# Kernel tuning notes

Measured on AMD Instinct MI355X. Metric: run time of the kernel, lower is better.

The kernel has to match this reference:

```python
"""Hybrid decoder layer stack: parallel MLA + RWKV-7 token mixers merged by per-channel sigmoid gates,
squared-ReLU channel mixer, Gemma-3n-style gated per-layer input embeddings, final RMSNorm.

Inputs:
  x          (BATCH, SEQ, D_MODEL) float32   residual stream
  p          (DEPTH, BATCH, SEQ, 256) float32 per-layer input embeddings
  positions  (BATCH, SEQ) int32              absolute token positions (rotary)
  + per-layer parameters stacked along a leading DEPTH axis, and a final norm gain.
Output:
  (BATCH, SEQ, D_MODEL)
"""
import jax, jax.numpy as jnp
from jax import lax

D_MODEL = 1024
BATCH = 4
SEQ = 8192
DEPTH = 1

MLA_HEADS = 8
QK_NOPE_DIM = 64
QK_ROPE_DIM = 32
QK_HEAD_DIM = QK_NOPE_DIM + QK_ROPE_DIM
V_HEAD_DIM = 64
Q_LORA_RANK = 384
KV_LORA_RANK = 256
ROPE_THETA = 10000.0
Q_BLOCK = 128
RWKV_HEADS = 8
RWKV_HEAD_DIM = 64
RWKV_DIM = RWKV_HEADS * RWKV_HEAD_DIM
DECAY_LORA = 64
AAA_LORA = 64
GATE_LORA = 128
GN_EPS = RWKV_HEAD_DIM * 1e-5
MLA_COLS = Q_LORA_RANK + KV_LORA_RANK + QK_ROPE_DIM
RWKV_COLS = 3 * RWKV_DIM + DECAY_LORA + AAA_LORA + GATE_LORA
GATE_COLS = 2 * D_MODEL
IN_COLS = MLA_COLS + RWKV_COLS + GATE_COLS
D_FF = 4 * D_MODEL
PLE_DIM = 256
RMS_EPS = 1e-6


def rmsnorm(x, g):
    xf = x.astype(jnp.float32)
    y = xf * lax.rsqrt(jnp.mean(xf * xf, axis=-1, keepdims=True) + RMS_EPS)
    return (y * g.astype(jnp.float32)).astype(x.dtype)


def rope_tables(positions):
    half = QK_ROPE_DIM // 2
    inv_freq = ROPE_THETA ** (-jnp.arange(half, dtype=jnp.float32) / half)
    ang = positions.astype(jnp.float32)[..., None] * inv_freq
    return jnp.cos(ang), jnp.sin(ang)


def apply_rope(x, cos, sin):
    xf = x.astype(jnp.float32)
    x1, x2 = jnp.split(xf, 2, axis=-1)
    out = jnp.concatenate([x1 * cos - x2 * sin, x2 * cos + x1 * sin], axis=-1)
    return out.astype(x.dtype)


def causal_block_attention(q, k, v, scale):
    """q,k: (B,S,H,Dqk), v: (B,S,H,Dv). Sweeps 128-query blocks over the causal key prefix."""
    S = q.shape[1]
    outs = []
    for blk in range(S // Q_BLOCK):
        q0 = blk * Q_BLOCK
        kend = q0 + Q_BLOCK
        qb = q[:, q0:kend]
        s = jnp.einsum('bqhd,bkhd->bhqk', qb, k[:, :kend]).astype(jnp.float32) * scale
        mask = jnp.arange(kend)[None, :] <= (q0 + jnp.arange(Q_BLOCK))[:, None]
        s = jnp.where(mask, s, jnp.float32(-1e30))
        prob = jax.nn.softmax(s, axis=-1).astype(v.dtype)
        outs.append(jnp.einsum('bhqk,bkhd->bqhd', prob, v[:, :kend]))
    return jnp.concatenate(outs, axis=1)


def mla_branch(z, cos, sin, g_q_a, w_uq, g_kv_a, w_ukv, w_o_mla):
    B, S, _ = z.shape
    c_q, c_kv, k_pe = jnp.split(z, [Q_LORA_RANK, Q_LORA_RANK + KV_LORA_RANK], axis=-1)
    q = (rmsnorm(c_q, g_q_a) @ w_uq).reshape(B, S, MLA_HEADS, QK_HEAD_DIM)
    q_nope, q_pe = jnp.split(q, [QK_NOPE_DIM], axis=-1)
    q_pe = apply_rope(q_pe, cos[:, :, None, :], sin[:, :, None, :])
    kv = (rmsnorm(c_kv, g_kv_a) @ w_ukv).reshape(B, S, MLA_HEADS, QK_NOPE_DIM + V_HEAD_DIM)
    k_nope, v = jnp.split(kv, [QK_NOPE_DIM], axis=-1)
    k_pe = apply_rope(k_pe, cos, sin)
    qh = jnp.concatenate([q_nope, q_pe], axis=-1)
    kh = jnp.concatenate([k_nope, jnp.broadcast_to(k_pe[:, :, None, :], (B, S, MLA_HEADS, QK_ROPE_DIM))], axis=-1)
    o = causal_block_attention(qh, kh, v, QK_HEAD_DIM ** -0.5)
    return o.reshape(B, S, MLA_HEADS * V_HEAD_DIM) @ w_o_mla


def token_shift(z, mu):
    prev = jnp.pad(z, ((0, 0), (1, 0), (0, 0)))[:, :-1]
    return z + (prev - z) * mu


def wkv7_scan(r, decay, k, v, a_vec, b_vec):
    """All inputs (B,S,H,N) float32. State (B,H,Nv,Nk):
    S_t = S_{t-1} diag(decay_t) + (S_{t-1} a_t) b_t^T + v_t k_t^T ;  y_t = S_t r_t"""
    B, S, H, N = r.shape

    def step(state, inp):
        r_t, d_t, k_t, v_t, a_t, b_t = inp
        sa = jnp.einsum('bhvk,bhk->bhv', state, a_t)
        state = (state * d_t[:, :, None, :] + sa[..., None] * b_t[:, :, None, :]
                 + v_t[..., None] * k_t[:, :, None, :])
        return state, jnp.einsum('bhvk,bhk->bhv', state, r_t)

    xs = tuple(jnp.moveaxis(t, 1, 0) for t in (r, decay, k, v, a_vec, b_vec))
    _, ys = lax.scan(step, jnp.zeros((B, H, N, N), jnp.float32), xs)
    return jnp.moveaxis(ys, 0, 1)


def rwkv7_branch(z, mu_rwkv, w0, w2, a0, a2, g2, k_k, k_a, r_k, ln_x_w, ln_x_b, w_o_rwkv):
    B, S, _ = z.shape
    f32 = jnp.float32
    z = token_shift(z, mu_rwkv)
    r, k, v, w_lo, a_lo, g_lo = jnp.split(
        z, [RWKV_DIM, 2 * RWKV_DIM, 3 * RWKV_DIM, 3 * RWKV_DIM + DECAY_LORA,
            3 * RWKV_DIM + DECAY_LORA + AAA_LORA], axis=-1)
    w_log = -jax.nn.softplus(-(w0.astype(f32) + (jnp.tanh(w_lo) @ w2).astype(f32))) - 0.5
    decay = jnp.exp(-jnp.exp(w_log))
    a = jax.nn.sigmoid(a0.astype(f32) + (a_lo @ a2).astype(f32))
    g = jax.nn.sigmoid(g_lo) @ g2
    hs = (B, S, RWKV_HEADS, RWKV_HEAD_DIM)
    r = r.astype(f32).reshape(hs)
    k = k.astype(f32)
    v = v.astype(f32).reshape(hs)
    kk = (k * k_k.astype(f32)).reshape(hs)
    kk = kk / jnp.maximum(jnp.linalg.norm(kk, axis=-1, keepdims=True), 1e-12)
    k = (k * (1.0 + (a - 1.0) * k_a.astype(f32))).reshape(hs)
    a = a.reshape(hs)
    decay = decay.reshape(hs)
    y = wkv7_scan(r, decay, k, v, -kk, kk * a)
    mean = jnp.mean(y, axis=-1, keepdims=True)
    var = jnp.mean(jnp.square(y - mean), axis=-1, keepdims=True)
    y = ((y - mean) * lax.rsqrt(var + GN_EPS)).reshape(B, S, RWKV_DIM)
    y = y * ln_x_w.astype(f32) + ln_x_b.astype(f32)
    bonus = jnp.sum(r * k * r_k.astype(f32), axis=-1, keepdims=True) * v
    y = (y + bonus.reshape(B, S, RWKV_DIM)).astype(z.dtype) * g
    return y @ w_o_rwkv


def setup_inputs(seed: int = 0) -> dict:
    key = jax.random.key(seed)
    ks = jax.random.split(key, 40)
    f32 = jnp.float32
    L = DEPTH

    def nrm(k, shape, fan_in):
        return jax.random.normal(k, shape, f32) * (fan_in ** -0.5)

    def gain(k, shape):
        return 1.0 + 0.02 * jax.random.normal(k, shape, f32)

    H, N = RWKV_HEADS, RWKV_HEAD_DIM
    return {
        "x": jax.random.normal(ks[0], (BATCH, SEQ, D_MODEL), f32),
        "p": jax.random.normal(ks[1], (DEPTH, BATCH, SEQ, PLE_DIM), f32),
        "positions": (jax.random.randint(ks[2], (BATCH, 1), 0, 1024, jnp.int32)
                      + jnp.arange(SEQ, dtype=jnp.int32)[None, :]),
        "g_mix": gain(ks[3], (L, D_MODEL)),
        "w_in": nrm(ks[4], (L, D_MODEL, IN_COLS), D_MODEL),
        "g_q_a": gain(ks[5], (L, Q_LORA_RANK)),
        "w_uq": nrm(ks[6], (L, Q_LORA_RANK, MLA_HEADS * QK_HEAD_DIM), Q_LORA_RANK),
        "g_kv_a": gain(ks[7], (L, KV_LORA_RANK)),
        "w_ukv": nrm(ks[8], (L, KV_LORA_RANK, MLA_HEADS * (QK_NOPE_DIM + V_HEAD_DIM)), KV_LORA_RANK),
        "w_o_mla": nrm(ks[9], (L, MLA_HEADS * V_HEAD_DIM, D_MODEL), MLA_HEADS * V_HEAD_DIM),
        "mu_rwkv": jax.random.uniform(ks[10], (L, RWKV_COLS), f32),
        "w0": jax.random.uniform(ks[11], (L, RWKV_DIM), f32, -6.5, -1.5),
        "w2": nrm(ks[12], (L, DECAY_LORA, RWKV_DIM), DECAY_LORA),
        "a0": 0.1 * jax.random.normal(ks[13], (L, RWKV_DIM), f32),
        "a2": nrm(ks[14], (L, AAA_LORA, RWKV_DIM), AAA_LORA),
        "g2": nrm(ks[15], (L, GATE_LORA, RWKV_DIM), GATE_LORA),
        "k_k": 0.85 + 0.02 * jax.random.normal(ks[16], (L, RWKV_DIM), f32),
        "k_a": gain(ks[17], (L, RWKV_DIM)),
        "r_k": 0.1 * jax.random.normal(ks[18], (L, H, N), f32),
        "ln_x_w": gain(ks[19], (L, RWKV_DIM)),
        "ln_x_b": 0.02 * jax.random.normal(ks[20], (L, RWKV_DIM), f32),
        "w_o_rwkv": nrm(ks[21], (L, RWKV_DIM, D_MODEL), RWKV_DIM),
        "w_out": nrm(ks[22], (L, D_MODEL, D_MODEL), D_MODEL),
        "g_ffn": gain(ks[23], (L, D_MODEL)),
        "w_ffn_up": nrm(ks[24], (L, D_MODEL, D_FF), D_MODEL),
        "w_ffn_down": nrm(ks[25], (L, D_FF, D_MODEL), D_FF),
        "g_ple": gain(ks[26], (L, D_MODEL)),
        "w_ple_gate": nrm(ks[27], (L, D_MODEL, D_MODEL), D_MODEL),
        "w_ple_proj": nrm(ks[28], (L, PLE_DIM, D_MODEL), PLE_DIM),
        "g_final": gain(ks[29], (D_MODEL,)),
    }


def reference(x, p, positions, g_mix, w_in, g_q_a, w_uq, g_kv_a, w_ukv, w_o_mla,
              mu_rwkv, w0, w2, a0, a2, g2, k_k, k_a, r_k, ln_x_w, ln_x_b, w_o_rwkv,
              w_out, g_ffn, w_ffn_up, w_ffn_down, g_ple, w_ple_gate, w_ple_proj, g_final):
    cos, sin = rope_tables(positions)
    for i in range(DEPTH):
        h = rmsnorm(x, g_mix[i])
        z = h @ w_in[i]
        z_mla, z_rwkv, z_gate = jnp.split(z, [MLA_COLS, MLA_COLS + RWKV_COLS], axis=-1)
        y_a = mla_branch(z_mla, cos, sin, g_q_a[i], w_uq[i], g_kv_a[i], w_ukv[i], w_o_mla[i])
        y_b = rwkv7_branch(z_rwkv, mu_rwkv[i], w0[i], w2[i], a0[i], a2[i], g2[i], k_k[i], k_a[i],
                           r_k[i], ln_x_w[i], ln_x_b[i], w_o_rwkv[i])
        gate = jax.nn.sigmoid(z_gate)
        gate_a, gate_b = jnp.split(gate, 2, axis=-1)
        x = x + (gate_a * y_a + gate_b * y_b) @ w_out[i]
        h = rmsnorm(x, g_ffn[i])
        x = x + jnp.square(jax.nn.relu(h @ w_ffn_up[i])) @ w_ffn_down[i]
        ple_gate = jax.nn.sigmoid(rmsnorm(x, g_ple[i]) @ w_ple_gate[i])
        x = x + ple_gate * (p[i] @ w_ple_proj[i])
    return rmsnorm(x, g_final)
```

## Files before the change

### kernel.hip

```cpp
#include <hip/hip_runtime.h>
#include <hip/hip_cooperative_groups.h>
#include <stdint.h>
#include <stdio.h>
namespace cg = cooperative_groups;

#ifndef MK_MULTI
#define MK_MULTI 0
#endif

typedef unsigned short bf16_t;
typedef short bf16x8 __attribute__((ext_vector_type(8)));
typedef float f32x4 __attribute__((ext_vector_type(4)));
typedef unsigned u32x4 __attribute__((ext_vector_type(4)));
typedef unsigned u32x2 __attribute__((ext_vector_type(2)));
#define LAS __attribute__((address_space(3)))

constexpr int T_TOK = 32768, SEQ = 8192, DM = 1024;
constexpr int NPH = 12;
constexpr float RMS_EPS = 1e-6f;
constexpr float QSCALE = 0.10206207261596577f * 1.4426950408889634f;

constexpr size_t MiB = 1ull << 20;
constexpr size_t OFF_BAR = 0, OFF_QUEUE = 16384, ZERO_BYTES = 32768;
constexpr size_t OFF_SS1 = 65536, OFF_SS2 = OFF_SS1 + 131072, OFF_RSQ = OFF_SS2 + 131072, OFF_RSKV = OFF_RSQ + 131072;
// ... 158 lines not shown
        else if (kt + 1 < nk) asm volatile("s_waitcnt vmcnt(4)" ::: "memory");
        else asm volatile("s_waitcnt vmcnt(0)" ::: "memory");
        __builtin_amdgcn_s_barrier();
        asm volatile("" ::: "memory");
        if (kt + 3 < nk) GC_ISSUE(kt + 3);
        const unsigned sa = lbase + (unsigned)((kt & 3) * 16384) + aoff, sb = lbase + (unsigned)((kt & 3) * 16384) + boff;
        bf16x8 a0, a1, a2, a3, b0, b1, b2, b3;
        GC_RD(a0, sa, 0); GC_RD(b0, sb, 0); GC_RD(a1, sa, 1024); GC_RD(b1, sb, 1024);
        GC_RD(a2, sa, 2048); GC_RD(b2, sb, 2048); GC_RD(a3, sa, 3072); GC_RD(b3, sb, 3072);
#define GC_MMA(mi, ni, A_, B_) acc[mi][ni] = __builtin_amdgcn_mfma_f32_16x16x32_bf16(B_, A_, acc[mi][ni], 0, 0, 0)
        asm volatile("s_waitcnt lgkmcnt(4)" : "+v"(a0), "+v"(a1), "+v"(b0), "+v"(b1) :: "memory");
        GC_MMA(0, 0, a0, b0); GC_MMA(0, 1, a0, b1); GC_MMA(1, 0, a1, b0); GC_MMA(1, 1, a1, b1);
        asm volatile("s_waitcnt lgkmcnt(2)" : "+v"(a2), "+v"(b2) :: "memory");
        GC_MMA(0, 2, a0, b2); GC_MMA(1, 2, a1, b2); GC_MMA(2, 0, a2, b0); GC_MMA(2, 1, a2, b1); GC_MMA(2, 2, a2, b2);
        asm volatile("s_waitcnt lgkmcnt(0)" : "+v"(a3), "+v"(b3) :: "memory");
        GC_MMA(0, 3, a0, b3); GC_MMA(1, 3, a1, b3); GC_MMA(2, 3, a2, b3); GC_MMA(3, 0, a3, b0); GC_MMA(3, 1, a3, b1); GC_MMA(3, 2, a3, b2); GC_MMA(3, 3, a3, b3);
    }
    __syncthreads();
}
__device__ __forceinline__ bool tile_map(int iter, int MT, int NT, int& rt, int& ct) {
    const int G = gridDim.x;
    if ((G & 7) == 0 && (MT & 63) == 0) {
        const int x = blockIdx.x & 7, lb = (blockIdx.x >> 3) * 2 + VHALF, nlb = (G >> 3) * 2, MTx = MT >> 3;
        const int li = lb + iter * nlb;
        if (li >= MTx * NT) return false;
        const int per = 8 * NT, rg = li / per, r = li - rg * per;
        ct = r >> 3; rt = x * MTx + rg * 8 + (r & 7);
        return true;
    }
    const int it = VB + iter * VG;
    if (it >= MT * NT) return false;
    rt = it / NT; ct = it - rt * NT; return true;
}
__device__ __forceinline__ void gemm8(const bf16_t* A, int lda, const bf16_t* Bt, int ldb, int K, f32x4 (&acc)[8][4], unsigned char* lds, bool pre = false, const bf16_t* nA = nullptr, const bf16_t* nBt = nullptr) {
    const int tid = tidx512(), l = tid & 63, w = __builtin_amdgcn_readfirstlane(tid >> 6), wr = w >> 2, wc = w & 3, fr = l & 15, fq = l >> 4;
#pragma unroll
    for (int i = 0; i < 8; ++i)
#pragma unroll
        for (int j = 0; j < 4; ++j) acc[i][j] = (f32x4){0.f, 0.f, 0.f, 0.f};
    const int nk = K >> 6;
    const int rin = l >> 3, skc = (l & 7) ^ (rin & 7);
    const bf16_t* ga = A + (size_t)(w * 32 + rin) * lda + skc * 8;
    const bf16_t* gb = Bt + (size_t)(w * 32 + rin) * ldb + skc * 8;
    LAS unsigned char* L = (LAS unsigned char*)lds + w * 4096;
#define G8_ISSUE(kt_) do { LAS unsigned char* Ld_ = L + ((kt_) & 1) * 65536; \
        __builtin_amdgcn_global_load_lds((const unsigned*)(ga + (kt_) * 64), (LAS unsigned*)(Ld_), 16, 0, 0); \
        __builtin_amdgcn_global_load_lds((const unsigned*)(ga + (size_t)8 * lda + (kt_) * 64), (LAS unsigned*)(Ld_ + 1024), 16, 0, 0); \
        __builtin_amdgcn_global_load_lds((const unsigned*)(ga + (size_t)16 * lda + (kt_) * 64), (LAS unsigned*)(Ld_ + 2048), 16, 0, 0); \
        __builtin_amdgcn_global_load_lds((const unsigned*)(ga + (size_t)24 * lda + (kt_) * 64), (LAS unsigned*)(Ld_ + 3072), 16, 0, 0); \
        __builtin_amdgcn_global_load_lds((const unsigned*)(gb + (kt_) * 64), (LAS unsigned*)(Ld_ + 32768), 16, 0, 0); \
        __builtin_amdgcn_global_load_lds((const unsigned*)(gb + (size_t)8 * ldb + (kt_) * 64), (LAS unsigned*)(Ld_ + 32768 + 1024), 16, 0, 0); \
        __builtin_amdgcn_global_load_lds((const unsigned*)(gb + (size_t)16 * ldb + (kt_) * 64), (LAS unsigned*)(Ld_ + 32768 + 2048), 16, 0, 0); \
        __builtin_amdgcn_global_load_lds((const unsigned*)(gb + (size_t)24 * ldb + (kt_) * 64), (LAS unsigned*)(Ld_ + 32768 + 3072), 16, 0, 0); } while (0)
    const unsigned lbase = (unsigned)(size_t)(LAS unsigned char*)lds;
    const unsigned arow = (unsigned)((wr * 128 + fr) * 128), brow = (unsigned)(32768 + (wc * 64 + fr) * 128);
    const unsigned sw0 = (unsigned)(((0 + fq) ^ (fr & 7)) * 16), sw1 = (unsigned)(((4 + fq) ^ (fr & 7)) * 16);
    if (!pre) {
        asm volatile("s_waitcnt vmcnt(0)" ::: "memory");
        __syncthreads();
        G8_ISSUE(0);
    }
#define G8_MMA(mi, ni, A_, B_) acc[mi][ni] = __builtin_amdgcn_mfma_f32_16x16x32_bf16(B_, A_, acc[mi][ni], 0, 0, 0)
#define G8_HALF(sa, sb, F1, F2, F3, F4) do { \
        bf16x8 a0, a1, a2, a3, b0, b1, b2, b3, c0, c1, c2, c3; \
        GC_RD(b0, sb, 0); GC_RD(b1, sb, 2048); GC_RD(b2, sb, 4096); GC_RD(b3, sb, 6144); \
        GC_RD(a0, sa, 0); GC_RD(a1, sa, 2048); GC_RD(a2, sa, 4096); GC_RD(a3, sa, 6144); \
        asm volatile("s_waitcnt lgkmcnt(2)" : "+v"(b0), "+v"(b1), "+v"(b2), "+v"(b3), "+v"(a0), "+v"(a1) :: "memory"); \
        G8_MMA(0, 0, a0, b0); G8_MMA(0, 1, a0, b1); G8_MMA(0, 2, a0, b2); G8_MMA(0, 3, a0, b3); \
        G8_MMA(1, 0, a1, b0); G8_MMA(1, 1, a1, b1); G8_MMA(1, 2, a1, b2); G8_MMA(1, 3, a1, b3); \
        F1; \
        asm volatile("s_waitcnt lgkmcnt(0)" : "+v"(a2), "+v"(a3) :: "memory"); \
        G8_MMA(2, 0, a2, b0); G8_MMA(2, 1, a2, b1); G8_MMA(2, 2, a2, b2); G8_MMA(2, 3, a2, b3); \
        G8_MMA(3, 0, a3, b0); G8_MMA(3, 1, a3, b1); G8_MMA(3, 2, a3, b2); G8_MMA(3, 3, a3, b3); \
        GC_RD(c0, sa, 8192); GC_RD(c1, sa, 10240); GC_RD(c2, sa, 12288); GC_RD(c3, sa, 14336); \
        F2; \
        asm volatile("s_waitcnt lgkmcnt(2)" : "+v"(c0), "+v"(c1) :: "memory"); \
        G8_MMA(4, 0, c0, b0); G8_MMA(4, 1, c0, b1); G8_MMA(4, 2, c0, b2); G8_MMA(4, 3, c0, b3); \
        G8_MMA(5, 0, c1, b0); G8_MMA(5, 1, c1, b1); G8_MMA(5, 2, c1, b2); G8_MMA(5, 3, c1, b3); \
        F3; \
        asm volatile("s_waitcnt lgkmcnt(0)" : "+v"(c2), "+v"(c3) :: "memory"); \
        G8_MMA(6, 0, c2, b0); G8_MMA(6, 1, c2, b1); G8_MMA(6, 2, c2, b2); G8_MMA(6, 3, c2, b3); \
        G8_MMA(7, 0, c3, b0); G8_MMA(7, 1, c3, b1); G8_MMA(7, 2, c3, b2); G8_MMA(7, 3, c3, b3); \
        F4; } while (0)
#define G8_PA(kt_, j) __builtin_amdgcn_global_load_lds((const unsigned*)(ga + (size_t)(8 * (j)) * lda + (kt_) * 64), (LAS unsigned*)(L + ((kt_) & 1) * 65536 + 1024 * (j)), 16, 0, 0)
#define G8_PB(kt_, j) __builtin_amdgcn_global_load_lds((const unsigned*)(gb + (size_t)(8 * (j)) * ldb + (kt_) * 64), (LAS unsigned*)(L + ((kt_) & 1) * 65536 + 32768 + 1024 * (j)), 16, 0, 0)
    for (int kt = 0; kt < nk; ++kt) {
        asm volatile("s_waitcnt vmcnt(0)" ::: "memory");
        __builtin_amdgcn_s_barrier();
        asm volatile("" ::: "memory");
        const bool nxt = kt + 1 < nk;
        const unsigned slot = lbase + (unsigned)((kt & 1) * 65536);
        const unsigned sa0 = slot + arow + sw0, sb0 = slot + brow + sw0, sa1 = slot + arow + sw1, sb1 = slot + brow + sw1;
        __builtin_amdgcn_s_setprio(1);
        G8_HALF(sa0, sb0,
                if (nxt) { G8_PA(kt + 1, 0); G8_PB(kt + 1, 0); },
                if (nxt) { G8_PA(kt + 1, 1); G8_PB(kt + 1, 1); },
                if (nxt) { G8_PA(kt + 1, 2); G8_PB(kt + 1, 2); },
                if (nxt) { G8_PA(kt + 1, 3); G8_PB(kt + 1, 3); });
        G8_HALF(sa1, sb1, (void)0, (void)0, (void)0, (void)0);
        __builtin_amdgcn_s_setprio(0);
    }
    __syncthreads();
    if (nA) {
        const bf16_t* ga2 = nA + (size_t)(w * 32 + rin) * lda + skc * 8;
        const bf16_t* gb2 = nBt + (size_t)(w * 32 + rin) * ldb + skc * 8;
#pragma unroll
        for (int j = 0; j < 4; ++j) {
            __builtin_amdgcn_global_load_lds((const unsigned*)(ga2 + (size_t)(8 * j) * lda), (LAS unsigned*)(L + 1024 * j), 16, 0, 0);
            __builtin_amdgcn_global_load_lds((const unsigned*)(gb2 + (size_t)(8 * j) * ldb), (LAS unsigned*)(L + 32768 + 1024 * j), 16, 0, 0);
        }
    }
}
__device__ __forceinline__ bool tile_map8(int iter, int MT, int NT, int& rt, int& ct) {
    const int G = gridDim.x;
    if ((G & 7) == 0 && (MT & 63) == 0) {
        const int x = blockIdx.x & 7, lb = blockIdx.x >> 3, nlb = G >> 3, MTx = MT >> 3;
        const int li = lb + iter * nlb;
        if (li >= MTx * NT) return false;
        const int per = 4 * NT, rg = li / per, r = li - rg * per;
        ct = r >> 2; rt = x * MTx + rg * 4 + (r & 3);
        return true;
    }
    const int it = (int)blockIdx.x + iter * G;
    if (it >= MT * NT) return false;
    rt = it / NT; ct = it - rt * NT; return true;
}
#define EPI8_IDS const int tid_ = tidx512(), l_ = tid_ & 63, w_ = tid_ >> 6, wr = w_ >> 2, wc = w_ & 3, fr = l_ & 15, fq = l_ >> 4; (void)wr; (void)wc; (void)fr; (void)fq;
#define EPI_IDS const int tid_ = tidx(), l_ = tid_ & 63, w_ = tid_ >> 6, wr = w_ >> 1, wc = w_ & 1, fr = l_ & 15, fq = l_ >> 4; (void)wr; (void)wc; (void)fr; (void)fq;

__device__ void transpose_job(const float* __restrict__ W, int K, int ldw, int rows, int mode, int perm, const float* __restrict__ gs, bf16_t* __restrict__ Wt, int gtid, int gthreads) {
    const int nch = rows * (K >> 3), nnb = rows >> 3;
    for (int id = gtid; id < nch; id += gthreads) {
        const int tile = id >> 6, lane = id & 63;
        const int n = (tile % nnb) * 8 + (lane & 7), kc = (tile / nnb) * 8 + (lane >> 3);
        int nn = n;
        if (perm) { const int j = n & 31; nn = (n & ~31) + ((j >> 2) & 3) * 8 + (j >> 4) * 4 + (j & 3); }
        int col = nn;
        if (mode == 1) col = (nn >> 6) * 128 + (nn & 63); else if (mode == 2) col = (nn >> 6) * 128 + 64 + (nn & 63);
        float v[8];
#pragma unroll
        for (int j = 0; j < 8; ++j) { const int k = kc * 8 + j; float x = W[(size_t)k * ldw + col]; if (gs) x *= gs[k]; v[j] = x; }
        *(u32x4*)(Wt + (size_t)n * K + kc * 8) = pack8(v);
    }
}
// ... 18 lines not shown
__device__ void phase0(const Params& p) {
    unsigned char* ws = lnd(p.ws);
    const int gtid = VB * 256 + tidx(), gth = VG * 256;
    transpose_job(IN(4), 1024, 4512, 4512, 0, 1, nullptr, (bf16_t*)(ws + W_IN), gtid, gth);
    transpose_job(IN(6), 384, 768, 768, 0, 0, IN(5), (bf16_t*)(ws + W_UQ), gtid, gth);
    transpose_job(IN(8), 256, 1024, 512, 1, 1, IN(7), (bf16_t*)(ws + W_KN), gtid, gth);
    transpose_job(IN(8), 256, 1024, 512, 2, 0, IN(7), (bf16_t*)(ws + W_V), gtid, gth);
    transpose_job(IN(9), 512, 1024, 1024, 0, 1, nullptr, (bf16_t*)(ws + W_OA), gtid, gth);
    transpose_job(IN(12), 64, 512, 512, 0, 1, nullptr, (bf16_t*)(ws + W_W2), gtid, gth);
    transpose_job(IN(14), 64, 512, 512, 0, 1, nullptr, (bf16_t*)(ws + W_A2), gtid, gth);
    transpose_job(IN(15), 128, 512, 512, 0, 1, nullptr, (bf16_t*)(ws + W_G2), gtid, gth);
    transpose_job(IN(21), 512, 1024, 1024, 0, 1, nullptr, (bf16_t*)(ws + W_OB), gtid, gth);
    transpose_job(IN(22), 1024, 1024, 1024, 0, 1, nullptr, (bf16_t*)(ws + W_OUT), gtid, gth);
    transpose_job(IN(24), 1024, 4096, 4096, 0, 1, IN(23), (bf16_t*)(ws + W_UP), gtid, gth);
    transpose_job(IN(25), 4096, 1024, 1024, 0, 1, nullptr, (bf16_t*)(ws + W_DN), gtid, gth);
    transpose_job(IN(27), 1024, 1024, 1024, 0, 1, IN(26), (bf16_t*)(ws + W_PG), gtid, gth);
    transpose_job(IN(28), 256, 1024, 1024, 0, 1, nullptr, (bf16_t*)(ws + W_PP), gtid, gth);
    {
        const float* pp = IN(1); bf16_t* pb = (bf16_t*)(ws + R_PB);
        for (int id = gtid; id < T_TOK * 256 / 8; id += gth) {
            const f32x4 a = *(const f32x4*)(pp + (size_t)id * 8), b = *(const f32x4*)(pp + (size_t)id * 8 + 4);
            u32x4 o; o.x = pk2(a[0], a[1]); o.y = pk2(a[2], a[3]); o.z = pk2(b[0], b[1]); o.w = pk2(b[2], b[3]);
            *(u32x4*)(pb + (size_t)id * 8) = o;
        }
    }
    { float* z = (float*)(ws + OFF_SS1); for (int id = gtid; id < 2 * T_TOK; id += gth) z[id] = 0.f; }
    rmsnorm_rows_bf16(IN(0), IN(3), (bf16_t*)(ws + R_A));
}

__device__ void phase1(const Params& p, unsigned char* lds8) {
    unsigned char* ws = lnd(p.ws); EPI8_IDS
    const bf16_t* h = (const bf16_t*)(ws + R_A); const bf16_t* Wt = (const bf16_t*)(ws + W_IN);
    bf16_t* zm = (bf16_t*)(ws + R_B); bf16_t* zr = (bf16_t*)(ws + R_C);
    int rt, ct; bool have = tile_map8(0, 128, 10, rt, ct), pre = false;
    for (int iter = 0; have; ++iter) {
        const int m0 = rt * 256, n0 = ct * 256;
        int rt2 = 0, ct2 = 0; const bool have2 = tile_map8(iter + 1, 128, 10, rt2, ct2);
        f32x4 acc[8][4];
        gemm8(h + (size_t)m0 * 1024, 1024, Wt + (size_t)n0 * 1024, 1024, 1024, acc, lds8, pre, have2 ? h + (size_t)rt2 * 256 * 1024 : nullptr, have2 ? Wt + (size_t)ct2 * 256 * 1024 : nullptr);
#pragma unroll
        for (int mi = 0; mi < 8; ++mi) {
            const int row = m0 + wr * 128 + mi * 16 + fr;
#pragma unroll
            for (int q = 0; q < 2; ++q) {
                const int col = n0 + wc * 64 + q * 32 + fq * 8;
                u32x4 o; o.x = pk2(acc[mi][2 * q][0], acc[mi][2 * q][1]); o.y = pk2(acc[mi][2 * q][2], acc[mi][2 * q][3]);
                o.z = pk2(acc[mi][2 * q + 1][0], acc[mi][2 * q + 1][1]); o.w = pk2(acc[mi][2 * q + 1][2], acc[mi][2 * q + 1][3]);
                if (col < 672) *(u32x4*)(zm + (size_t)row * 672 + col) = o;
                else if (col < 2464) *(u32x4*)(zr + (size_t)row * 1792 + (col - 672)) = o;
            }
        }
        pre = have2; rt = rt2; ct = ct2; have = have2;
    }
}

__device__ void phase2(const Params& p) {
    unsigned char* ws = lnd(p.ws);
    const bf16_t* zm = (const bf16_t*)(ws + R_B); const bf16_t* zr = (const bf16_t*)(ws + R_C);
    float* rsq = (float*)(ws + OFF_RSQ); float* rskv = (float*)(ws + OFF_RSKV); float* cs = (float*)(ws + OFF_CS);
    bf16_t* kpe = (bf16_t*)(ws + R_G);
    bf16_t* lin = (bf16_t*)(ws + R_A + 48 * MiB);
    bf16_t* rs = (bf16_t*)(ws + R_D); bf16_t* ks = rs + (size_t)T_TOK * 512; bf16_t* vs = ks + (size_t)T_TOK * 512;
    const float* mu = IN(10); const int* pos = (const int*)IN(2);
    const int l = tidx() & 63, gw = VB * 4 + (tidx() >> 6), nw = VG * 4;
    for (int tok = gw; tok < T_TOK; tok += nw) {
        const bf16_t* zrow = zm + (size_t)tok * 672;
        float sq = 0.f, skv = 0.f;
        {
            float f[8]; unpack8(*(const u32x4*)(zrow + l * 8), f);
            float s = 0.f;
#pragma unroll
            for (int j = 0; j < 8; ++j) s += f[j] * f[j];
            if (l < 48) sq += s; else skv += s;
            if (l < 16) { unpack8(*(const u32x4*)(zrow + (64 + l) * 8), f); s = 0.f;
#pragma unroll
                for (int j = 0; j < 8; ++j) s += f[j] * f[j];
                skv += s; }
        }
        sq = wave_sum(sq); skv = wave_sum(skv);
        if (l == 0) { rsq[tok] = rsqrtf(sq * (1.0f / 384.0f) + RMS_EPS); rskv[tok] = rsqrtf(skv * (1.0f / 256.0f) + RMS_EPS); }
        if (l < 16) {
            const float invf = powf(10000.0f, -(float)l * (1.0f / 16.0f));
            const float ang = (float)pos[tok] * invf;
            float sn, c; sincosf(ang, &sn, &c);
            cs[(size_t)tok * 32 + l] = c; cs[(size_t)tok * 32 + 16 + l] = sn;
// ... 358 lines not shown
        if (c + 1 < NCH) do_chunk(c + 1, RC);
        if (c + 2 < NCH) do_chunk(c + 2, RA);
    }
    asm volatile("s_waitcnt vmcnt(0)" ::: "memory");
}

__device__ __forceinline__ int pe_sw(int row) { return (0x78 >> (2 * ((row >> 2) & 3))) & 3; }
__device__ void attn_unit(const Params& p, int b, int h, int qblk, unsigned char* lds) {
    unsigned char* ws = lnd(p.ws);
    const bf16_t* Q = (const bf16_t*)(ws + R_A); const bf16_t* KN = (const bf16_t*)(ws + R_E); const bf16_t* VT = (const bf16_t*)(ws + R_F);
    const bf16_t* KP = (const bf16_t*)(ws + R_G); bf16_t* O = (bf16_t*)(ws + R_B);
    const int tid = tidx(), w = tid >> 6, l = tid & 63, fr = l & 15, g = l >> 4;
    const size_t tokb = (size_t)b * SEQ;
    const int q0 = qblk * 128 + w * 32;
    constexpr int BUFB = 21504, KP_OFF = 8192, VT_OFF = 12288;
    bf16x8 qf[2][3];
#pragma unroll
    for (int qi = 0; qi < 2; ++qi)
#pragma unroll
        for (int s = 0; s < 3; ++s) qf[qi][s] = *(const bf16x8*)(Q + (tokb + q0 + qi * 16 + fr) * 768 + h * 96 + s * 32 + g * 8);
    f32x4 o[4][2];
#pragma unroll
    for (int i = 0; i < 4; ++i) { o[i][0] = (f32x4){0.f, 0.f, 0.f, 0.f}; o[i][1] = (f32x4){0.f, 0.f, 0.f, 0.f}; }
    float mrun[2] = {-1e30f, -1e30f}, lsum[2] = {0.f, 0.f};
    const int ntiles = 2 * qblk + 2;
    const int kkey = tid >> 3, kkc = tid & 7;
    const int pkey = tid >> 2, pkc = tid & 3;
    const bf16_t* gkn = KN + (tokb + kkey) * 512 + h * 64 + kkc * 8;
    const bf16_t* gkp = KP + (tokb + pkey) * 32 + pkc * 8;
    const bf16_t* gvt = VT + ((size_t)h * 64 + kkey) * T_TOK + tokb + kkc * 8;
    const unsigned dkn = (unsigned)(kkey * 128 + ((kkc ^ (kkey & 7)) * 16));
    const unsigned dkp = (unsigned)(KP_OFF + pkey * 64 + ((pkc ^ pe_sw(pkey)) * 16));
    const unsigned dvt = (unsigned)(VT_OFF + kkey * 144 + kkc * 16);
    u32x4 rk0, rk1, rp, rv0, rv1;
    auto gload = [&](int kt) {
        rk0 = *(const u32x4*)(gkn + (size_t)kt * 64 * 512); rk1 = *(const u32x4*)(gkn + ((size_t)kt * 64 + 32) * 512);
        rp = *(const u32x4*)(gkp + (size_t)kt * 64 * 32);
        rv0 = *(const u32x4*)(gvt + kt * 64); rv1 = *(const u32x4*)(gvt + (size_t)32 * T_TOK + kt * 64);
    };
    auto lstore = [&](int buf) {
        unsigned char* d = lds + buf * BUFB;
        *(u32x4*)(d + dkn) = rk0; *(u32x4*)(d + dkn + 32 * 128) = rk1; *(u32x4*)(d + dkp) = rp;
        *(u32x4*)(d + dvt) = rv0; *(u32x4*)(d + dvt + 32 * 144) = rv1;
    };
    const unsigned kfo0 = (unsigned)(fr * 128 + (((0 + g) ^ (fr & 7)) * 16)), kfo1 = (unsigned)(fr * 128 + (((4 + g) ^ (fr & 7)) * 16));
    const unsigned kfo2 = (unsigned)(KP_OFF + fr * 64 + ((g ^ pe_sw(fr)) * 16));
    const unsigned vfo = (unsigned)(VT_OFF + fr * 144 + g * 8);
    __syncthreads();
    gload(0); lstore(0);
    __syncthreads();
    for (int kt = 0; kt < ntiles; ++kt) {
        const unsigned char* d = lds + (kt & 1) * BUFB;
        if (kt + 1 < ntiles) gload(kt + 1);
        f32x4 s_[4][2];
#pragma unroll
        for (int j = 0; j < 4; ++j) {
            const bf16x8 k0 = *(const bf16x8*)(d + kfo0 + j * 2048), k1 = *(const bf16x8*)(d + kfo1 + j * 2048), k2 = *(const bf16x8*)(d + kfo2 + j * 1024);
#pragma unroll
            for (int qi = 0; qi < 2; ++qi) {
                f32x4 a = {0.f, 0.f, 0.f, 0.f};
                a = __builtin_amdgcn_mfma_f32_16x16x32_bf16(k0, qf[qi][0], a, 0, 0, 0);
                a = __builtin_amdgcn_mfma_f32_16x16x32_bf16(k1, qf[qi][1], a, 0, 0, 0);
                a = __builtin_amdgcn_mfma_f32_16x16x32_bf16(k2, qf[qi][2], a, 0, 0, 0);
                s_[j][qi] = a;
            }
        }
        if (kt * 64 + 63 > q0) {
#pragma unroll
            for (int j = 0; j < 4; ++j)
#pragma unroll
                for (int qi = 0; qi < 2; ++qi)
#pragma unroll
                    for (int r = 0; r < 4; ++r) { const int key = kt * 64 + j * 16 + g * 4 + r, q = q0 + qi * 16 + fr; if (key > q) s_[j][qi][r] = -1e30f; }
        }
        bf16x8 pf[2][2];
#pragma unroll
        for (int qi = 0; qi < 2; ++qi) {
            float mx = -1e30f;
#pragma unroll
            for (int j = 0; j < 4; ++j) mx = fmaxf(mx, fmaxf(fmaxf(s_[j][qi][0], s_[j][qi][1]), fmaxf(s_[j][qi][2], s_[j][qi][3])));
            mx = fmaxf(mx, __shfl_xor(mx, 16)); mx = fmaxf(mx, __shfl_xor(mx, 32));
            const float mn = fmaxf(mrun[qi], mx);
            const float alpha = __builtin_amdgcn_exp2f(mrun[qi] - mn);
            mrun[qi] = mn;
            float psum = 0.f;
#pragma unroll
            for (int j = 0; j < 4; ++j)
#pragma unroll
                for (int r = 0; r < 4; ++r) { const float pv = __builtin_amdgcn_exp2f(s_[j][qi][r] - mn); s_[j][qi][r] = pv; psum += pv; }
            lsum[qi] = lsum[qi] * alpha + psum;
#pragma unroll
            for (int dt = 0; dt < 4; ++dt) o[dt][qi] = o[dt][qi] * alpha;
#pragma unroll
            for (int ksx = 0; ksx < 2; ++ksx) {
                u32x4 pw; pw.x = pk2(s_[2 * ksx][qi][0], s_[2 * ksx][qi][1]); pw.y = pk2(s_[2 * ksx][qi][2], s_[2 * ksx][qi][3]);
                pw.z = pk2(s_[2 * ksx + 1][qi][0], s_[2 * ksx + 1][qi][1]); pw.w = pk2(s_[2 * ksx + 1][qi][2], s_[2 * ksx + 1][qi][3]);
                pf[ksx][qi] = __builtin_bit_cast(bf16x8, pw);
            }
        }
#pragma unroll
        for (int ksx = 0; ksx < 2; ++ksx)
#pragma unroll
            for (int dt = 0; dt < 4; ++dt) {
                const u32x2 v0 = *(const u32x2*)(d + vfo + dt * 16 * 144 + ksx * 64), v1 = *(const u32x2*)(d + vfo + dt * 16 * 144 + ksx * 64 + 32);
                u32x4 vw; vw.x = v0.x; vw.y = v0.y; vw.z = v1.x; vw.w = v1.y;
                const bf16x8 vf = __builtin_bit_cast(bf16x8, vw);
                o[dt][0] = __builtin_amdgcn_mfma_f32_16x16x32_bf16(vf, pf[ksx][0], o[dt][0], 0, 0, 0);
                o[dt][1] = __builtin_amdgcn_mfma_f32_16x16x32_bf16(vf, pf[ksx][1], o[dt][1], 0, 0, 0);
            }
        if (kt + 1 < ntiles) lstore((kt + 1) & 1);
        __syncthreads();
    }
#pragma unroll
    for (int qi = 0; qi < 2; ++qi) {
        float lt = lsum[qi]; lt += __shfl_xor(lt, 16); lt += __shfl_xor(lt, 32);
        const float inv = 1.0f / lt;
        const size_t tok = tokb + q0 + qi * 16 + fr;
#pragma unroll
        for (int dt = 0; dt < 4; ++dt) {
            const f32x4 v = o[dt][qi] * inv;
            u32x2 ow; ow.x = pk2(v[0], v[1]); ow.y = pk2(v[2], v[3]);
            *(u32x2*)(O + tok * 512 + h * 64 + dt * 16 + g * 4) = ow;
        }
    }
}

__device__ void phase4(const Params& p, unsigned char* lds, int* s_item, int rep) {
    if (VHALF == 0) {
        for (int si = blockIdx.x; si < 128; si += gridDim.x) {
            __builtin_amdgcn_s_setprio(3);
            scan_consumer(p, si, lds);
            __builtin_amdgcn_s_setprio(0);
        }
    } else {
        for (int si = blockIdx.x; si < 128; si += gridDim.x) scan_producer(p, si, lds - 65536);
    }
    unsigned* queue = (unsigned*)(p.ws + OFF_QUEUE) + 512 * rep;
    const int myx = (int)(xb_xcc_id() & 7u);
    for (;;) {
        __syncthreads();
        if (threadIdx.x == 0) {
            int code = -1;
            for (int k = 0; k < 8; ++k) {
                const int xx = (myx + k) & 7;
                const unsigned it = atomicAdd(queue + xx * 16, 2u);
// ... 107 lines not shown
    for (int q = 0; q < 2; ++q) { xn[2 * q] = *(const f32x4*)(xin + (size_t)row0 * DM + col0 + q * 32); xn[2 * q + 1] = *(const f32x4*)(xin + (size_t)row0 * DM + col0 + q * 32 + 4); }
    if (ss_in) sn = ss_in[row0];
#pragma unroll
    for (int mi = 0; mi < 8; ++mi) {
        const int row = row0 + mi * 16;
        f32x4 xc[4]; const float sc_in = sn;
#pragma unroll
        for (int i = 0; i < 4; ++i) xc[i] = xn[i];
        if (mi < 7) {
#pragma unroll
            for (int q = 0; q < 2; ++q) { xn[2 * q] = *(const f32x4*)(xin + (size_t)(row + 16) * DM + col0 + q * 32); xn[2 * q + 1] = *(const f32x4*)(xin + (size_t)(row + 16) * DM + col0 + q * 32 + 4); }
            if (ss_in) sn = ss_in[row + 16];
        }
        float sc = 1.0f;
        if (ss_in) { const float r = rsqrtf(sc_in * (1.0f / DM) + RMS_EPS); sc = r * r; }
        float ss = 0.f;
#pragma unroll
        for (int q = 0; q < 2; ++q) {
            const int col = col0 + q * 32;
            const f32x4 v0 = xc[2 * q] + acc[mi][2 * q] * sc, v1 = xc[2 * q + 1] + acc[mi][2 * q + 1] * sc;
            *(f32x4*)(xo + (size_t)row * DM + col) = v0; *(f32x4*)(xo + (size_t)row * DM + col + 4) = v1;
            u32x4 o; o.x = pk2(v0[0], v0[1]); o.y = pk2(v0[2], v0[3]); o.z = pk2(v1[0], v1[1]); o.w = pk2(v1[2], v1[3]);
            *(u32x4*)(xb + (size_t)row * DM + col) = o;
            ss += (v0[0] * v0[0] + v0[1] * v0[1] + v0[2] * v0[2] + v0[3] * v0[3]) + (v1[0] * v1[0] + v1[1] * v1[1] + v1[2] * v1[2] + v1[3] * v1[3]);
        }
        ss += __shfl_xor(ss, 16); ss += __shfl_xor(ss, 32);
        if (fq == 0) atomicAdd(ssq + row, ss);
    }
}

__device__ void phase7(const Params& p, unsigned char* lds8) {
    unsigned char* ws = lnd(p.ws);
    const bf16_t* mo = (const bf16_t*)(ws + R_D);
    int rt, ct; bool have = tile_map8(0, 128, 4, rt, ct), pre = false;
    for (int iter = 0; have; ++iter) {
        const int m0 = rt * 256, n0 = ct * 256;
        int rt2 = 0, ct2 = 0; const bool have2 = tile_map8(iter + 1, 128, 4, rt2, ct2);
        f32x4 acc[8][4];
        gemm8(mo + (size_t)m0 * 1024, 1024, (const bf16_t*)(ws + W_OUT) + (size_t)n0 * 1024, 1024, 1024, acc, lds8, pre, have2 ? mo + (size_t)rt2 * 256 * 1024 : nullptr, have2 ? (const bf16_t*)(ws + W_OUT) + (size_t)ct2 * 256 * 1024 : nullptr);
        epi_residual8(acc, m0, n0, IN(0), lnd(p.out), (bf16_t*)(ws + R_A), (float*)(ws + OFF_SS1), nullptr);
        pre = have2; rt = rt2; ct = ct2; have = have2;
    }
}
__device__ void phase8(const Params& p, unsigned char* lds8) {
    unsigned char* ws = lnd(p.ws); EPI8_IDS
    const bf16_t* xb = (const bf16_t*)(ws + R_A); bf16_t* u = (bf16_t*)(ws + R_U);
    int rt, ct; bool have = tile_map8(0, 128, 16, rt, ct), pre = false;
    for (int iter = 0; have; ++iter) {
        const int m0 = rt * 256, n0 = ct * 256;
        int rt2 = 0, ct2 = 0; const bool have2 = tile_map8(iter + 1, 128, 16, rt2, ct2);
        f32x4 acc[8][4];
        gemm8(xb + (size_t)m0 * 1024, 1024, (const bf16_t*)(ws + W_UP) + (size_t)n0 * 1024, 1024, 1024, acc, lds8, pre, have2 ? xb + (size_t)rt2 * 256 * 1024 : nullptr, have2 ? (const bf16_t*)(ws + W_UP) + (size_t)ct2 * 256 * 1024 : nullptr);
#pragma unroll
        for (int mi = 0; mi < 8; ++mi) {
            const int row = m0 + wr * 128 + mi * 16 + fr;
#pragma unroll
            for (int q = 0; q < 2; ++q) {
                const int col = n0 + wc * 64 + q * 32 + fq * 8;
                float v[8];
#pragma unroll
                for (int r = 0; r < 4; ++r) { const float a = fmaxf(acc[mi][2 * q][r], 0.f), c = fmaxf(acc[mi][2 * q + 1][r], 0.f); v[r] = a * a; v[4 + r] = c * c; }
                *(u32x4*)(u + (size_t)row * 4096 + col) = pack8(v);
            }
        }
        pre = have2; rt = rt2; ct = ct2; have = have2;
    }
}
__device__ void phase9(const Params& p, unsigned char* lds8) {
    unsigned char* ws = lnd(p.ws);
    const bf16_t* u = (const bf16_t*)(ws + R_U);
    int rt, ct; bool have = tile_map8(0, 128, 4, rt, ct), pre = false;
    for (int iter = 0; have; ++iter) {
        const int m0 = rt * 256, n0 = ct * 256;
        int rt2 = 0, ct2 = 0; const bool have2 = tile_map8(iter + 1, 128, 4, rt2, ct2);
        f32x4 acc[8][4];
        gemm8(u + (size_t)m0 * 4096, 4096, (const bf16_t*)(ws + W_DN) + (size_t)n0 * 4096, 4096, 4096, acc, lds8, pre, have2 ? u + (size_t)rt2 * 256 * 4096 : nullptr, have2 ? (const bf16_t*)(ws + W_DN) + (size_t)ct2 * 256 * 4096 : nullptr);
        epi_residual8(acc, m0, n0, lnd(p.out), lnd(p.out), (bf16_t*)(ws + R_A), (float*)(ws + OFF_SS2), (const float*)(ws + OFF_SS1));
        pre = have2; rt = rt2; ct = ct2; have = have2;
    }
}
__device__ void phase10(const Params& p, unsigned char* lds8) {
    unsigned char* ws = lnd(p.ws); EPI8_IDS
    const bf16_t* xb = (const bf16_t*)(ws + R_A); const bf16_t* pb = (const bf16_t*)(ws + R_PB);
    const float* ss2 = (const float*)(ws + OFF_SS2);
    float* xo = lnd(p.out);
    bf16_t* ppb = (bf16_t*)(ws + R_B);
    for (int iter = 0, rt, ct; tile_map8(iter, 128, 4, rt, ct); ++iter) {
        const int m0 = rt * 256, n0 = ct * 256;
        const int row0 = m0 + wr * 128 + fr, col0 = n0 + wc * 64 + fq * 8;
        f32x4 acc[8][4];
        gemm8(pb + (size_t)m0 * 256, 256, (const bf16_t*)(ws + W_PP) + (size_t)n0 * 256, 256, 256, acc, lds8);
#pragma unroll
        for (int mi = 0; mi < 8; ++mi) {
#pragma unroll
            for (int q = 0; q < 2; ++q) {
                u32x4 o; o.x = pk2(acc[mi][2 * q][0], acc[mi][2 * q][1]); o.y = pk2(acc[mi][2 * q][2], acc[mi][2 * q][3]);
                o.z = pk2(acc[mi][2 * q + 1][0], acc[mi][2 * q + 1][1]); o.w = pk2(acc[mi][2 * q + 1][2], acc[mi][2 * q + 1][3]);
                *(u32x4*)(ppb + (size_t)(row0 + mi * 16) * 1024 + col0 + q * 32) = o;
            }
        }
        gemm8(xb + (size_t)m0 * 1024, 1024, (const bf16_t*)(ws + W_PG) + (size_t)n0 * 1024, 1024, 1024, acc, lds8);
        {
            f32x4 xn[4]; u32x4 pn[2]; float sn;
#pragma unroll
            for (int q = 0; q < 2; ++q) { xn[2 * q] = *(const f32x4*)(xo + (size_t)row0 * DM + col0 + q * 32); xn[2 * q + 1] = *(const f32x4*)(xo + (size_t)row0 * DM + col0 + q * 32 + 4);
                                          pn[q] = *(const u32x4*)(ppb + (size_t)row0 * 1024 + col0 + q * 32); }
            sn = ss2[row0];
#pragma unroll
            for (int mi = 0; mi < 8; ++mi) {
                const int row = row0 + mi * 16;
                f32x4 xc[4]; u32x4 pc[2]; const float rstd = rsqrtf(sn * (1.0f / DM) + RMS_EPS);
// ... 96 lines not shown
```

Baseline: 2.765 ms.

## Drop cross-tile GEMM prefetch and deepen attention KV register prefetch to two tiles

Removes the cross-tile prefetch from the persistent GEMM loops, so each gemm8 call again waits and issues its own first k-tile load. The attention kernel now keeps two register sets of K/V loads and issues the global load two tiles ahead, alternating sets in a loop unrolled by two. The aim is to hide global load latency better in attention, at the cost of more registers. The GEMM tile-boundary stall returns. Looping kt by two with no odd-tile guard assumes the tile count is always even.

```diff
diff --git a/kernel.hip b/kernel.hip
--- a/kernel.hip
+++ b/kernel.hip
@@ -214,7 +214,7 @@
     if (it >= MT * NT) return false;
     rt = it / NT; ct = it - rt * NT; return true;
 }
-__device__ __forceinline__ void gemm8(const bf16_t* A, int lda, const bf16_t* Bt, int ldb, int K, f32x4 (&acc)[8][4], unsigned char* lds, bool pre = false, const bf16_t* nA = nullptr, const bf16_t* nBt = nullptr) {
+__device__ __forceinline__ void gemm8(const bf16_t* A, int lda, const bf16_t* Bt, int ldb, int K, f32x4 (&acc)[8][4], unsigned char* lds) {
     const int tid = tidx512(), l = tid & 63, w = __builtin_amdgcn_readfirstlane(tid >> 6), wr = w >> 2, wc = w & 3, fr = l & 15, fq = l >> 4;
 #pragma unroll
     for (int i = 0; i < 8; ++i)
@@ -237,11 +237,9 @@
     const unsigned lbase = (unsigned)(size_t)(LAS unsigned char*)lds;
     const unsigned arow = (unsigned)((wr * 128 + fr) * 128), brow = (unsigned)(32768 + (wc * 64 + fr) * 128);
     const unsigned sw0 = (unsigned)(((0 + fq) ^ (fr & 7)) * 16), sw1 = (unsigned)(((4 + fq) ^ (fr & 7)) * 16);
-    if (!pre) {
-        asm volatile("s_waitcnt vmcnt(0)" ::: "memory");
-        __syncthreads();
-        G8_ISSUE(0);
-    }
+    asm volatile("s_waitcnt vmcnt(0)" ::: "memory");
+    __syncthreads();
+    G8_ISSUE(0);
 #define G8_MMA(mi, ni, A_, B_) acc[mi][ni] = __builtin_amdgcn_mfma_f32_16x16x32_bf16(B_, A_, acc[mi][ni], 0, 0, 0)
 #define G8_HALF(sa, sb, F1, F2, F3, F4) do { \
         bf16x8 a0, a1, a2, a3, b0, b1, b2, b3, c0, c1, c2, c3; \
@@ -283,15 +281,6 @@
         __builtin_amdgcn_s_setprio(0);
     }
     __syncthreads();
-    if (nA) {
-        const bf16_t* ga2 = nA + (size_t)(w * 32 + rin) * lda + skc * 8;
-        const bf16_t* gb2 = nBt + (size_t)(w * 32 + rin) * ldb + skc * 8;
-#pragma unroll
-        for (int j = 0; j < 4; ++j) {
-            __builtin_amdgcn_global_load_lds((const unsigned*)(ga2 + (size_t)(8 * j) * lda), (LAS unsigned*)(L + 1024 * j), 16, 0, 0);
-            __builtin_amdgcn_global_load_lds((const unsigned*)(gb2 + (size_t)(8 * j) * ldb), (LAS unsigned*)(L + 32768 + 1024 * j), 16, 0, 0);
-        }
-    }
 }
 __device__ __forceinline__ bool tile_map8(int iter, int MT, int NT, int& rt, int& ct) {
     const int G = gridDim.x;
@@ -376,12 +365,10 @@
     unsigned char* ws = lnd(p.ws); EPI8_IDS
     const bf16_t* h = (const bf16_t*)(ws + R_A); const bf16_t* Wt = (const bf16_t*)(ws + W_IN);
     bf16_t* zm = (bf16_t*)(ws + R_B); bf16_t* zr = (bf16_t*)(ws + R_C);
-    int rt, ct; bool have = tile_map8(0, 128, 10, rt, ct), pre = false;
-    for (int iter = 0; have; ++iter) {
+    for (int iter = 0, rt, ct; tile_map8(iter, 128, 10, rt, ct); ++iter) {
         const int m0 = rt * 256, n0 = ct * 256;
-        int rt2 = 0, ct2 = 0; const bool have2 = tile_map8(iter + 1, 128, 10, rt2, ct2);
         f32x4 acc[8][4];
-        gemm8(h + (size_t)m0 * 1024, 1024, Wt + (size_t)n0 * 1024, 1024, 1024, acc, lds8, pre, have2 ? h + (size_t)rt2 * 256 * 1024 : nullptr, have2 ? Wt + (size_t)ct2 * 256 * 1024 : nullptr);
+        gemm8(h + (size_t)m0 * 1024, 1024, Wt + (size_t)n0 * 1024, 1024, 1024, acc, lds8);
 #pragma unroll
         for (int mi = 0; mi < 8; ++mi) {
             const int row = m0 + wr * 128 + mi * 16 + fr;
@@ -394,7 +381,6 @@
                 else if (col < 2464) *(u32x4*)(zr + (size_t)row * 1792 + (col - 672)) = o;
             }
         }
-        pre = have2; rt = rt2; ct = ct2; have = have2;
     }
 }
 
@@ -819,26 +805,28 @@
     const unsigned dkn = (unsigned)(kkey * 128 + ((kkc ^ (kkey & 7)) * 16));
     const unsigned dkp = (unsigned)(KP_OFF + pkey * 64 + ((pkc ^ pe_sw(pkey)) * 16));
     const unsigned dvt = (unsigned)(VT_OFF + kkey * 144 + kkc * 16);
-    u32x4 rk0, rk1, rp, rv0, rv1;
-    auto gload = [&](int kt) {
-        rk0 = *(const u32x4*)(gkn + (size_t)kt * 64 * 512); rk1 = *(const u32x4*)(gkn + ((size_t)kt * 64 + 32) * 512);
-        rp = *(const u32x4*)(gkp + (size_t)kt * 64 * 32);
-        rv0 = *(const u32x4*)(gvt + kt * 64); rv1 = *(const u32x4*)(gvt + (size_t)32 * T_TOK + kt * 64);
+    struct KVSet { u32x4 rk0, rk1, rp, rv0, rv1; };
+    KVSet SA, SB;
+    auto gload = [&](int kt, KVSet& R) {
+        R.rk0 = *(const u32x4*)(gkn + (size_t)kt * 64 * 512); R.rk1 = *(const u32x4*)(gkn + ((size_t)kt * 64 + 32) * 512);
+        R.rp = *(const u32x4*)(gkp + (size_t)kt * 64 * 32);
+        R.rv0 = *(const u32x4*)(gvt + kt * 64); R.rv1 = *(const u32x4*)(gvt + (size_t)32 * T_TOK + kt * 64);
     };
-    auto lstore = [&](int buf) {
+    auto lstore = [&](int buf, const KVSet& R) {
         unsigned char* d = lds + buf * BUFB;
-        *(u32x4*)(d + dkn) = rk0; *(u32x4*)(d + dkn + 32 * 128) = rk1; *(u32x4*)(d + dkp) = rp;
-        *(u32x4*)(d + dvt) = rv0; *(u32x4*)(d + dvt + 32 * 144) = rv1;
+        *(u32x4*)(d + dkn) = R.rk0; *(u32x4*)(d + dkn + 32 * 128) = R.rk1; *(u32x4*)(d + dkp) = R.rp;
+        *(u32x4*)(d + dvt) = R.rv0; *(u32x4*)(d + dvt + 32 * 144) = R.rv1;
     };
     const unsigned kfo0 = (unsigned)(fr * 128 + (((0 + g) ^ (fr & 7)) * 16)), kfo1 = (unsigned)(fr * 128 + (((4 + g) ^ (fr & 7)) * 16));
     const unsigned kfo2 = (unsigned)(KP_OFF + fr * 64 + ((g ^ pe_sw(fr)) * 16));
     const unsigned vfo = (unsigned)(VT_OFF + fr * 144 + g * 8);
     __syncthreads();
-    gload(0); lstore(0);
+    gload(0, SA); lstore(0, SA);
+    gload(1, SB);
     __syncthreads();
-    for (int kt = 0; kt < ntiles; ++kt) {
+    auto tile_body = [&](int kt, const KVSet& NXT, KVSet& FREE) {
         const unsigned char* d = lds + (kt & 1) * BUFB;
-        if (kt + 1 < ntiles) gload(kt + 1);
+        if (kt + 2 < ntiles) gload(kt + 2, FREE);
         f32x4 s_[4][2];
 #pragma unroll
         for (int j = 0; j < 4; ++j) {
@@ -895,9 +883,10 @@
                 o[dt][0] = __builtin_amdgcn_mfma_f32_16x16x32_bf16(vf, pf[ksx][0], o[dt][0], 0, 0, 0);
                 o[dt][1] = __builtin_amdgcn_mfma_f32_16x16x32_bf16(vf, pf[ksx][1], o[dt][1], 0, 0, 0);
             }
-        if (kt + 1 < ntiles) lstore((kt + 1) & 1);
+        if (kt + 1 < ntiles) lstore((kt + 1) & 1, NXT);
         __syncthreads();
-    }
+    };
+    for (int kt = 0; kt < ntiles; kt += 2) { tile_body(kt, SB, SA); tile_body(kt + 1, SA, SB); }
 #pragma unroll
     for (int qi = 0; qi < 2; ++qi) {
         float lt = lsum[qi]; lt += __shfl_xor(lt, 16); lt += __shfl_xor(lt, 32);
@@ -1071,25 +1060,20 @@
 __device__ void phase7(const Params& p, unsigned char* lds8) {
     unsigned char* ws = lnd(p.ws);
     const bf16_t* mo = (const bf16_t*)(ws + R_D);
-    int rt, ct; bool have = tile_map8(0, 128, 4, rt, ct), pre = false;
-    for (int iter = 0; have; ++iter) {
+    for (int iter = 0, rt, ct; tile_map8(iter, 128, 4, rt, ct); ++iter) {
         const int m0 = rt * 256, n0 = ct * 256;
-        int rt2 = 0, ct2 = 0; const bool have2 = tile_map8(iter + 1, 128, 4, rt2, ct2);
         f32x4 acc[8][4];
-        gemm8(mo + (size_t)m0 * 1024, 1024, (const bf16_t*)(ws + W_OUT) + (size_t)n0 * 1024, 1024, 1024, acc, lds8, pre, have2 ? mo + (size_t)rt2 * 256 * 1024 : nullptr, have2 ? (const bf16_t*)(ws + W_OUT) + (size_t)ct2 * 256 * 1024 : nullptr);
+        gemm8(mo + (size_t)m0 * 1024, 1024, (const bf16_t*)(ws + W_OUT) + (size_t)n0 * 1024, 1024, 1024, acc, lds8);
         epi_residual8(acc, m0, n0, IN(0), lnd(p.out), (bf16_t*)(ws + R_A), (float*)(ws + OFF_SS1), nullptr);
-        pre = have2; rt = rt2; ct = ct2; have = have2;
     }
 }
 __device__ void phase8(const Params& p, unsigned char* lds8) {
     unsigned char* ws = lnd(p.ws); EPI8_IDS
     const bf16_t* xb = (const bf16_t*)(ws + R_A); bf16_t* u = (bf16_t*)(ws + R_U);
-    int rt, ct; bool have = tile_map8(0, 128, 16, rt, ct), pre = false;
-    for (int iter = 0; have; ++iter) {
+    for (int iter = 0, rt, ct; tile_map8(iter, 128, 16, rt, ct); ++iter) {
         const int m0 = rt * 256, n0 = ct * 256;
-        int rt2 = 0, ct2 = 0; const bool have2 = tile_map8(iter + 1, 128, 16, rt2, ct2);
         f32x4 acc[8][4];
-        gemm8(xb + (size_t)m0 * 1024, 1024, (const bf16_t*)(ws + W_UP) + (size_t)n0 * 1024, 1024, 1024, acc, lds8, pre, have2 ? xb + (size_t)rt2 * 256 * 1024 : nullptr, have2 ? (const bf16_t*)(ws + W_UP) + (size_t)ct2 * 256 * 1024 : nullptr);
+        gemm8(xb + (size_t)m0 * 1024, 1024, (const bf16_t*)(ws + W_UP) + (size_t)n0 * 1024, 1024, 1024, acc, lds8);
 #pragma unroll
         for (int mi = 0; mi < 8; ++mi) {
             const int row = m0 + wr * 128 + mi * 16 + fr;
@@ -1102,20 +1086,16 @@
                 *(u32x4*)(u + (size_t)row * 4096 + col) = pack8(v);
             }
         }
-        pre = have2; rt = rt2; ct = ct2; have = have2;
     }
 }
 __device__ void phase9(const Params& p, unsigned char* lds8) {
     unsigned char* ws = lnd(p.ws);
     const bf16_t* u = (const bf16_t*)(ws + R_U);
-    int rt, ct; bool have = tile_map8(0, 128, 4, rt, ct), pre = false;
-    for (int iter = 0; have; ++iter) {
+    for (int iter = 0, rt, ct; tile_map8(iter, 128, 4, rt, ct); ++iter) {
         const int m0 = rt * 256, n0 = ct * 256;
-        int rt2 = 0, ct2 = 0; const bool have2 = tile_map8(iter + 1, 128, 4, rt2, ct2);
         f32x4 acc[8][4];
-        gemm8(u + (size_t)m0 * 4096, 4096, (const bf16_t*)(ws + W_DN) + (size_t)n0 * 4096, 4096, 4096, acc, lds8, pre, have2 ? u + (size_t)rt2 * 256 * 4096 : nullptr, have2 ? (const bf16_t*)(ws + W_DN) + (size_t)ct2 * 256 * 4096 : nullptr);
+        gemm8(u + (size_t)m0 * 4096, 4096, (const bf16_t*)(ws + W_DN) + (size_t)n0 * 4096, 4096, 4096, acc, lds8);
         epi_residual8(acc, m0, n0, lnd(p.out), lnd(p.out), (bf16_t*)(ws + R_A), (float*)(ws + OFF_SS2), (const float*)(ws + OFF_SS1));
-        pre = have2; rt = rt2; ct = ct2; have = have2;
     }
 }
 __device__ void phase10(const Params& p, unsigned char* lds8) {
```

New measurement: 2.725 ms. Within noise of the previous version (-1.5%).
